# Kernel tuning notes

Measured on AMD Instinct MI355X. Metric: run time of the kernel, lower is better.

## Reference

```python
import math
import jax
import jax.numpy as jnp
from jax import lax

D_MODEL = 1024
BATCH = 8
SEQ = 4096
DEPTH = 4

GRID_W = 64
CTX_LEN = 256
D_MIX = D_MODEL
D_S5 = D_MIX // 2
S5_GROUP = 16
S5_GROUPS = D_S5 // S5_GROUP
S5_STATE = 64
D_LRU = D_MIX - D_S5
LRU_HEADS = 8
LRU_HEAD_DIM = D_LRU // LRU_HEADS
CONV_W = 4
CONV_LEFT = CONV_W // 2
LRU_C = 8.0
D_IN = D_S5 + 2 * D_LRU
D_FF = -(-(8 * D_MODEL) // (3 * 256)) * 256
N_DIR = 2
EPS = 1e-6


def rms_norm(x, g):
    xf = x.astype(jnp.float32)
    var = jnp.mean(xf * xf, axis=-1, keepdims=True)
    return (xf * lax.rsqrt(var + EPS)).astype(x.dtype) * g


def adaln(cond, w, b):
    m = (jax.nn.silu(cond) @ w + b)[..., None, :]
    return jnp.split(m, 6, axis=-1)


def to_col_major(t, rows):
    b, l, ch = t.shape
    return t.reshape(b, rows, GRID_W, ch).transpose(0, 2, 1, 3).reshape(b, l, ch)


def from_col_major(t, rows):
    b, l, ch = t.shape
    return t.reshape(b, GRID_W, rows, ch).transpose(0, 2, 1, 3).reshape(b, l, ch)


def _real_combine(left, right):
    a1, b1 = left
    a2, b2 = right
    return a1 * a2, a2 * b1 + b2


def _cplx_combine(left, right):
    ar1, ai1, br1, bi1 = left
    ar2, ai2, br2, bi2 = right
    return (ar2 * ar1 - ai2 * ai1,
            ar2 * ai1 + ai2 * ar1,
            ar2 * br1 - ai2 * bi1 + br2,
            ar2 * bi1 + ai2 * br1 + bi2)


def linear_scan(a, b, h0, reverse):
    if h0 is not None:
        edge = -1 if reverse else 0
        b = b.at[:, edge].add(a[:, edge] * h0)
    _, h = lax.associative_scan(_real_combine, (a, b), axis=1, reverse=reverse)
    return h


def s5_discretise(a_re, a_im, log_dt, b_re, b_im):
    dt = jnp.exp(log_dt)[:, None]
    mag = jnp.exp(a_re * dt)
    ab_re = mag * jnp.cos(a_im * dt)
    ab_im = mag * jnp.sin(a_im * dt)
    den = a_re * a_re + a_im * a_im
    nr = ab_re - 1.0
    f_re = (nr * a_re + ab_im * a_im) / den
    f_im = (ab_im * a_re - nr * a_im) / den
    bb_re = f_re[..., None] * b_re - f_im[..., None] * b_im
    bb_im = f_re[..., None] * b_im + f_im[..., None] * b_re
    return ab_re, ab_im, bb_re, bb_im


def s5_scan(u, disc, s0, reverse):
    ab_re, ab_im, bb_re, bb_im = disc
    b, l, _ = u.shape
    ug = u.reshape(b, l, S5_GROUPS, S5_GROUP)
    x_re = jnp.einsum('blgp,gnp->blgn', ug, bb_re)
    x_im = jnp.einsum('blgp,gnp->blgn', ug, bb_im)
    if s0 is not None:
        edge = -1 if reverse else 0
        s0_re, s0_im = s0
        x_re = x_re.at[:, edge].add(ab_re * s0_re - ab_im * s0_im)
        x_im = x_im.at[:, edge].add(ab_re * s0_im + ab_im * s0_re)
    a_re = jnp.broadcast_to(ab_re, (1, l) + ab_re.shape)
    a_im = jnp.broadcast_to(ab_im, (1, l) + ab_im.shape)
    _, _, s_re, s_im = lax.associative_scan(_cplx_combine, (a_re, a_im, x_re, x_im), axis=1, reverse=reverse)
    return s_re, s_im


def s5_readout(s_re, s_im, c_re, c_im):
    y = jnp.einsum('blgn,gpn->blgp', s_re, c_re) - jnp.einsum('blgn,gpn->blgp', s_im, c_im)
    b, l = y.shape[:2]
    return y.reshape(b, l, D_S5)


def s5_glu(y, w_glu, b_glu):
    y = jax.nn.gelu(y)
    return y * jax.nn.sigmoid(y @ w_glu + b_glu)


def centred_depthwise_conv(x, w, b):
    l = x.shape[1]
    xp = jnp.pad(x, ((0, 0), (CONV_LEFT, CONV_W - 1 - CONV_LEFT), (0, 0)))
    out = xp[:, 0:l] * w[0]
    for k in range(1, CONV_W):
        out = out + xp[:, k:k + l] * w[k]
    return out + b


def block_diag(x, w, b):
    xh = x.reshape(x.shape[:-1] + (LRU_HEADS, LRU_HEAD_DIM))
    return jnp.einsum('blhi,hij->blhj', xh, w).reshape(x.shape) + b


def rglru_coeffs(x, w_rg, b_rg, w_ig, b_ig, lam):
    r = jax.nn.sigmoid(block_diag(x, w_rg, b_rg))
    i = jax.nn.sigmoid(block_diag(x, w_ig, b_ig))
    log_a = -LRU_C * r * jax.nn.softplus(-lam)
    a = jnp.exp(log_a)
    mult = jnp.sqrt(-jnp.expm1(2.0 * log_a))
    return a, mult * (i * x)


def hybrid_mixer(h_lat, h_ctx, rows, need_ctx, w_in,
                 s5_a_re, s5_a_im, s5_log_dt, s5_b_re, s5_b_im, s5_c_re, s5_c_im, s5_d, s5_w_glu, s5_b_glu,
                 lru_conv_w, lru_conv_b, lru_w_rg, lru_b_rg, lru_w_ig, lru_b_ig, lru_lambda, w_out):
    split = [D_S5, D_S5 + D_LRU]
    u_lat, xr_lat, gr_lat = jnp.split(h_lat @ w_in, split, axis=-1)
    u_ctx, xr_ctx, gr_ctx = jnp.split(h_ctx @ w_in, split, axis=-1)

    ys_lat, ys_ctx = [s5_d * u_lat], [s5_d * u_ctx]
    for d, reverse in enumerate((False, True)):
        disc = s5_discretise(s5_a_re[d], s5_a_im[d], s5_log_dt[d], s5_b_re[d], s5_b_im[d])
        edge = 0 if reverse else -1
        sc_re, sc_im = s5_scan(u_ctx, disc, None, reverse)
        sl_re, sl_im = s5_scan(u_lat, disc, (sc_re[:, edge], sc_im[:, edge]), reverse)
        ys_lat.append(s5_readout(sl_re, sl_im, s5_c_re[d], s5_c_im[d]))
        if need_ctx:
            ys_ctx.append(s5_readout(sc_re, sc_im, s5_c_re[d], s5_c_im[d]))
    y_s5_lat = s5_glu(ys_lat[0] + ys_lat[1] + ys_lat[2], s5_w_glu, s5_b_glu)

    xc_lat = centred_depthwise_conv(to_col_major(xr_lat, rows), lru_conv_w, lru_conv_b)
    xc_ctx = centred_depthwise_conv(xr_ctx, lru_conv_w, lru_conv_b)
    hs_lat, hs_ctx = [], []
    for d, reverse in enumerate((False, True)):
        edge = 0 if reverse else -1
        a_c, b_c = rglru_coeffs(xc_ctx, lru_w_rg[d], lru_b_rg[d], lru_w_ig[d], lru_b_ig[d], lru_lambda[d])
        h_c = linear_scan(a_c, b_c, None, reverse)
        a_l, b_l = rglru_coeffs(xc_lat, lru_w_rg[d], lru_b_rg[d], lru_w_ig[d], lru_b_ig[d], lru_lambda[d])
        hs_lat.append(linear_scan(a_l, b_l, h_c[:, edge], reverse))
        hs_ctx.append(h_c)
    y_lru_lat = from_col_major(hs_lat[0] + hs_lat[1], rows) * jax.nn.gelu(gr_lat)
    out_lat = jnp.concatenate([y_s5_lat, y_lru_lat], axis=-1) @ w_out

    out_ctx = None
    if need_ctx:
        y_s5_ctx = s5_glu(ys_ctx[0] + ys_ctx[1] + ys_ctx[2], s5_w_glu, s5_b_glu)
        y_lru_ctx = (hs_ctx[0] + hs_ctx[1]) * jax.nn.gelu(gr_ctx)
        out_ctx = jnp.concatenate([y_s5_ctx, y_lru_ctx], axis=-1) @ w_out
    return out_lat, out_ctx


def swiglu(h, w_ffn_in, w_ffn_out):
    gate, up = jnp.split(h @ w_ffn_in, 2, axis=-1)
    return (jax.nn.silu(gate) * up) @ w_ffn_out


def setup_inputs(seed: int = 0) -> dict:
    key = jax.random.key(seed)
    ks = jax.random.split(key, 32)
    f32 = jnp.float32

    def nrm(k, shape, scale):
        return scale * jax.random.normal(k, shape, f32)

    L, G, N, P = DEPTH, S5_GROUPS, S5_STATE, S5_GROUP
    n_idx = jnp.arange(N, dtype=f32)
    a_pow_c = jax.random.uniform(ks[24], (L, N_DIR, D_LRU), f32, 0.9, 0.999)
    a0 = a_pow_c ** (1.0 / LRU_C)
    return {
        "x": nrm(ks[0], (BATCH, SEQ, D_MODEL), 1.0),
        "c": nrm(ks[1], (BATCH, D_MODEL), 1.0),
        "ctx": nrm(ks[2], (BATCH, CTX_LEN, D_MODEL), 1.0),
        "c_ctx": nrm(ks[3], (D_MODEL,), 1.0),
        "w_ada": nrm(ks[4], (L, D_MODEL, 6 * D_MODEL), D_MODEL ** -0.5),
        "b_ada": nrm(ks[5], (L, 6 * D_MODEL), 0.02),
        "norm_gains": 1.0 + nrm(ks[6], (L, 4, D_MODEL), 0.05),
        "w_in": nrm(ks[7], (L, D_MODEL, D_IN), D_MODEL ** -0.5),
        "s5_a_re": -0.5 + nrm(ks[8], (L, N_DIR, G, N), 0.01),
        "s5_a_im": math.pi * n_idx + nrm(ks[9], (L, N_DIR, G, N), 0.01),
        "s5_log_dt": jax.random.uniform(ks[10], (L, N_DIR, G), f32, math.log(1e-3), math.log(1e-1)),
        "s5_b_re": nrm(ks[11], (L, N_DIR, G, N, P), (2 * P) ** -0.5),
        "s5_b_im": nrm(ks[12], (L, N_DIR, G, N, P), (2 * P) ** -0.5),
        "s5_c_re": nrm(ks[13], (L, N_DIR, G, P, N), (2 * N) ** -0.5),
        "s5_c_im": nrm(ks[14], (L, N_DIR, G, P, N), (2 * N) ** -0.5),
        "s5_d": nrm(ks[15], (L, D_S5), 1.0),
        "s5_w_glu": nrm(ks[16], (L, D_S5, D_S5), D_S5 ** -0.5),
        "s5_b_glu": nrm(ks[17], (L, D_S5), 0.01),
        "lru_conv_w": nrm(ks[18], (L, CONV_W, D_LRU), CONV_W ** -0.5),
        "lru_conv_b": nrm(ks[19], (L, D_LRU), 0.01),
        "lru_w_rg": nrm(ks[20], (L, N_DIR, LRU_HEADS, LRU_HEAD_DIM, LRU_HEAD_DIM), LRU_HEAD_DIM ** -0.5),
        "lru_b_rg": nrm(ks[21], (L, N_DIR, D_LRU), 0.01),
        "lru_w_ig": nrm(ks[22], (L, N_DIR, LRU_HEADS, LRU_HEAD_DIM, LRU_HEAD_DIM), LRU_HEAD_DIM ** -0.5),
        "lru_b_ig": nrm(ks[23], (L, N_DIR, D_LRU), 0.01),
        "lru_lambda": jnp.log(a0) - jnp.log1p(-a0),
        "w_out": nrm(ks[25], (L, D_MIX, D_MODEL), D_MIX ** -0.5),
        "w_ffn_in": nrm(ks[26], (L, D_MODEL, 2 * D_FF), D_MODEL ** -0.5),
        "w_ffn_out": nrm(ks[27], (L, D_FF, D_MODEL), D_FF ** -0.5),
    }


def reference(x, c, ctx, c_ctx, w_ada, b_ada, norm_gains, w_in,
              s5_a_re, s5_a_im, s5_log_dt, s5_b_re, s5_b_im, s5_c_re, s5_c_im, s5_d, s5_w_glu, s5_b_glu,
              lru_conv_w, lru_conv_b, lru_w_rg, lru_b_rg, lru_w_ig, lru_b_ig, lru_lambda,
              w_out, w_ffn_in, w_ffn_out):
    rows = x.shape[1] // GRID_W
    for layer in range(DEPTH):
        need_ctx = layer < DEPTH - 1
        g_pre_mix, g_post_mix, g_pre_ffn, g_post_ffn = norm_gains[layer]
        sh1, sc1, gt1, sh2, sc2, gt2 = adaln(c, w_ada[layer], b_ada[layer])
        csh1, csc1, cgt1, csh2, csc2, cgt2 = adaln(c_ctx, w_ada[layer], b_ada[layer])

        h_lat = rms_norm(x, g_pre_mix) * (1.0 + sc1) + sh1
        h_ctx = rms_norm(ctx, g_pre_mix) * (1.0 + csc1) + csh1
        out_lat, out_ctx = hybrid_mixer(
            h_lat, h_ctx, rows, need_ctx, w_in[layer],
            s5_a_re[layer], s5_a_im[layer], s5_log_dt[layer], s5_b_re[layer], s5_b_im[layer],
            s5_c_re[layer], s5_c_im[layer], s5_d[layer], s5_w_glu[layer], s5_b_glu[layer],
            lru_conv_w[layer], lru_conv_b[layer], lru_w_rg[layer], lru_b_rg[layer],
            lru_w_ig[layer], lru_b_ig[layer], lru_lambda[layer], w_out[layer])
        x = x + gt1 * rms_norm(out_lat, g_post_mix)

        f_lat = swiglu(rms_norm(x, g_pre_ffn) * (1.0 + sc2) + sh2, w_ffn_in[layer], w_ffn_out[layer])
        x = x + gt2 * rms_norm(f_lat, g_post_ffn)

        if need_ctx:
            ctx = ctx + cgt1 * rms_norm(out_ctx, g_post_mix)
            f_ctx = swiglu(rms_norm(ctx, g_pre_ffn) * (1.0 + csc2) + csh2, w_ffn_in[layer], w_ffn_out[layer])
            ctx = ctx + cgt2 * rms_norm(f_ctx, g_post_ffn)
    return x
```

## Files before the change

kernel.hip:

```cpp
#include <hip/hip_runtime.h>
#include <hip/hip_cooperative_groups.h>
#include <cstdio>
namespace cg = cooperative_groups;

#define LAS __attribute__((address_space(3)))
#ifndef PM
#define PM 65535
#endif
#ifndef REP_LRU
#define REP_LRU 1
#endif
#ifndef REP_P0
#define REP_P0 1
#endif
#ifndef REP_CARRY
#define REP_CARRY 1
#endif
#ifndef REP_GEMM
#define REP_GEMM 1
#endif
typedef unsigned short bf16_t;
typedef short bf16x8 __attribute__((ext_vector_type(8)));
typedef float f32x4 __attribute__((ext_vector_type(4)));
typedef unsigned u32x4 __attribute__((ext_vector_type(4)));
typedef float f32x2 __attribute__((ext_vector_type(2)));

constexpr int D = 1024, NB = 8, SEQ = 4096, DEPTH = 4, CTXL = 256, POS = CTXL + SEQ, MTOK = NB * POS;
constexpr int DS5 = 512, NG = 32, DLRU = 512, NH = 8, DIN = 1536, DFF = 2816;
constexpr int TS = 32, SCH = POS / TS, MS = NB * SCH, MSP = 1280, K3 = 768, K1 = 512;
constexpr int LCH = 68;
constexpr float EPS = 1e-6f;
constexpr int LDS_BYTES = 147456;

constexpr size_t WS_CTXR = 0;
constexpr size_t WS_MOD = WS_CTXR + (size_t)NB * CTXL * D * 4;
constexpr size_t WS_WL = WS_MOD + 4 * 9 * 6144 * 4;
constexpr size_t WL_IN = 0, WL_GLU = WL_IN + 3145728, WL_OUT = WL_GLU + 524288, WL_FI = WL_OUT + 2097152, WL_FO = WL_FI + 11534336, WL_LRU = WL_FO + 5767168, WL_SIZE = WL_LRU + 262144;
constexpr size_t WS_BT3 = WS_WL + 4 * WL_SIZE;
constexpr size_t WS_BT1 = WS_BT3 + 25165824;
constexpr size_t WS_AT = WS_BT1 + 8388608;
constexpr size_t WS_BIG = WS_AT + 32768;
constexpr size_t WS_US5 = WS_BIG;
constexpr size_t WS_XG = WS_US5 + 62914560;
constexpr size_t WS_HLOC = WS_XG + 71303168;
constexpr size_t WS_Y1 = WS_HLOC + 35651584;
constexpr size_t BIG_SIZE = 205520896;
constexpr size_t WS_AFF = WS_BIG;
constexpr size_t WS_R2 = WS_BIG + BIG_SIZE;
constexpr size_t WS_R3 = WS_R2 + 71303168;
constexpr size_t WS_ROWSS = WS_R3 + 71303168;
constexpr size_t WS_LAGG = WS_ROWSS + 2228224;
constexpr size_t WS_LHIN = WS_LAGG + 4456448;
constexpr size_t WS_BAR = WS_LHIN + 2228224;
constexpr size_t WS_END = WS_BAR + 16384;

struct Args { const float* in[28]; float* out; unsigned char* ws; };
typedef const Args __attribute__((address_space(4)))* KArgP;
__device__ __forceinline__ KArgP kargs() { KArgP p = (KArgP)__builtin_amdgcn_kernarg_segment_ptr(); asm volatile("" : "+s"(p)); return p; }
__device__ __forceinline__ int fresh_tid() { int t = threadIdx.x; asm volatile("" : "+v"(t)); return t; }
__device__ __forceinline__ int fresh_bid() { int t = blockIdx.x; asm volatile("" : "+s"(t)); return t; }
__device__ __forceinline__ unsigned char* fresh_ws() { unsigned char* w = kargs()->ws; asm volatile("" : "+s"(w)); return w; }

__device__ __forceinline__ f32x2 mk2(float x, float y) { f32x2 r; r.x = x; r.y = y; return r; }
__device__ __forceinline__ unsigned cvt_pk_bf16(float lo, float hi) { unsigned r; asm("v_cvt_pk_bf16_f32 %0, %1, %2" : "=v"(r) : "v"(lo), "v"(hi)); return r; }
__device__ __forceinline__ float bf_lo(unsigned w) { return __uint_as_float(w << 16); }
__device__ __forceinline__ float bf_hi(unsigned w) { return __uint_as_float(w & 0xffff0000u); }
__device__ __forceinline__ float sigmoidf_(float x) { return __frcp_rn(1.0f + __expf(-x)); }
__device__ __forceinline__ float gelu_tanh(float x) { const float u = 1.5957691216057308f * (x + 0.044715f * x * x * x); return x * __frcp_rn(1.0f + __expf(-u)); }
__device__ __forceinline__ float siluf_(float x) { return x * __frcp_rn(1.0f + __expf(-x)); }

constexpr int BM = 256, BK = 64, HALF = 128, HTB = HALF * BK * 2, NXCD = 8, WGM = 8;
__device__ __forceinline__ int lds_byte(int r, int c) { const int st = (r >> 4) * 2 + (c >> 5), rr = r & 15, cc = c & 31, ob = rr * 64 + cc * 2; return st * 1024 + (ob ^ (((ob >> 9) & 1) << 5)); }
__device__ __forceinline__ void stage_rc(int b, int& R, int& C) { const int st = b / 1024, sb = b % 1024, swz = sb ^ (((sb >> 9) & 1) << 5); R = (st >> 1) * 16 + swz / 64; C = (st & 1) * 32 + (swz % 64) / 2; }
__device__ __forceinline__ int perm32(int rho) { const int n = rho >> 4, i = rho & 15; return 8 * (i >> 2) + 4 * n + (i & 3); }

struct Unit { const char* A; const char* B; int pm, pn, g; };

struct PlainOrder {
    const char* A; const char* B; size_t tA, tB; int nM, nN, nwg, G, c;
    __device__ void init(const void* A_, int lda, const void* B_, int ldb, int M, int N, int G_, int c_) {
        A = (const char*)A_; B = (const char*)B_; tA = (size_t)BM * lda * 2; tB = (size_t)BM * ldb * 2; nM = M / BM; nN = N / BM; nwg = nM * nN; G = G_; c = c_; }
    __device__ __forceinline__ bool next(int i, Unit& u) const {
        const long L = (long)i * G + c; if (L >= nwg) return false;
        int wgid = (int)L; { const int q = nwg / NXCD, r = nwg % NXCD, xcd = wgid % NXCD, off = wgid / NXCD; wgid = (xcd < r ? xcd * (q + 1) : r * (q + 1) + (xcd - r) * q) + off; }
        const int nig = WGM * nN, gid = wgid / nig, fm = gid * WGM, gsz = (nM - fm) < WGM ? (nM - fm) : WGM;
        u.pm = fm + ((wgid % nig) % gsz); u.pn = (wgid % nig) / gsz; u.g = 0;
        u.A = A + (size_t)u.pm * tA; u.B = B + (size_t)u.pn * tB; return true;
    }
};
struct BatchOrder {
    const char* A; const char* B; size_t tA, tB, gA, gB; int nM, nN, total, G, c;
    __device__ void init(const void* A_, int lda, size_t gA_, const void* B_, int ldb, size_t gB_, int nM_, int nN_, int ng, int G_, int c_) {
        A = (const char*)A_; B = (const char*)B_; tA = (size_t)BM * lda * 2; tB = (size_t)BM * ldb * 2; gA = gA_; gB = gB_; nM = nM_; nN = nN_; total = nM_ * nN_ * ng; G = G_; c = c_; }
    __device__ __forceinline__ bool next(int i, Unit& u) const {
        const long L = (long)i * G + c; if (L >= total) return false;
        const int per = nM * nN, g = (int)L / per, r = (int)L % per; u.g = g; u.pn = r / nM; u.pm = r % nM;
        u.A = A + (size_t)g * gA + (size_t)u.pm * tA; u.B = B + (size_t)g * gB + (size_t)u.pn * tB; return true;
    }
};

template <class Epi, class Sched>
__device__ __forceinline__ void gemm_phase(LAS unsigned char* lds, const int lda, const int ldb, const int K, const Sched& S, const Epi& E) {
    int tid_ = threadIdx.x; asm volatile("" : "+v"(tid_));
    const int tid = tid_, wid = __builtin_amdgcn_readfirstlane(tid >> 6), lane = tid & 63, wr = wid >> 2, wc = wid & 3, fr = lane & 15, fq = lane >> 4;
    const int nt = K / BK;
    unsigned voffA[2], voffB[2];
// ... 373 lines not shown
    const bool from_input = (MODE == 0) || (MODE == 1 && layer == 0);
    for (int R = gw; R < MTOK; R += GW) {
        const int b = R / POS, pos = R % POS; const bool isctx = pos < CTXL; const int cb = isctx ? 8 : b;
        const float* xsrc; float* xdst;
        if (isctx) { const size_t o = ((size_t)b * CTXL + pos) * D; xdst = (float*)(ws + WS_CTXR) + o; xsrc = from_input ? a->in[2] + o : xdst; }
        else { const size_t o = ((size_t)b * SEQ + (pos - CTXL)) * D; xdst = a->out + o; xsrc = from_input ? a->in[0] + o : xdst; }
        float x[16];
#pragma unroll
        for (int i = 0; i < 2; ++i) { const int c0 = lane * 8 + 512 * i; const f32x4 p = *(const f32x4*)(xsrc + c0), q = *(const f32x4*)(xsrc + c0 + 4);
            x[8 * i + 0] = p[0]; x[8 * i + 1] = p[1]; x[8 * i + 2] = p[2]; x[8 * i + 3] = p[3]; x[8 * i + 4] = q[0]; x[8 * i + 5] = q[1]; x[8 * i + 6] = q[2]; x[8 * i + 7] = q[3]; }
        if (MODE != 0) {
            const float* rs = (const float*)(ws + WS_ROWSS) + (size_t)R * 16;
            const f32x4 r0 = *(const f32x4*)rs, r1 = *(const f32x4*)(rs + 4), r2 = *(const f32x4*)(rs + 8), r3 = *(const f32x4*)(rs + 12);
            const float ss = ((r0[0] + r0[1]) + (r0[2] + r0[3])) + ((r1[0] + r1[1]) + (r1[2] + r1[3])) + ((r2[0] + r2[1]) + (r2[2] + r2[3])) + ((r3[0] + r3[1]) + (r3[2] + r3[3]));
            const float rstd = rsqrtf(ss * (1.0f / 1024.0f) + EPS);
            const bf16_t* o = (const bf16_t*)(ws + WS_R3) + (size_t)R * D;
            const float* gate = mod + ((size_t)layer * 9 + cb) * 6144 + (MODE == 1 ? 2 : 5) * 1024;
            const float* gpost = gains + ((size_t)layer * 4 + (MODE == 1 ? 1 : 3)) * 1024;
#pragma unroll
            for (int i = 0; i < 2; ++i) { const int c0 = lane * 8 + 512 * i; const u32x4 ov = *(const u32x4*)(o + c0);
                const float of[8] = {bf_lo(ov.x), bf_hi(ov.x), bf_lo(ov.y), bf_hi(ov.y), bf_lo(ov.z), bf_hi(ov.z), bf_lo(ov.w), bf_hi(ov.w)};
                const f32x4 g0 = *(const f32x4*)(gate + c0), g1 = *(const f32x4*)(gate + c0 + 4), p0 = *(const f32x4*)(gpost + c0), p1 = *(const f32x4*)(gpost + c0 + 4);
#pragma unroll
                for (int e = 0; e < 4; ++e) { x[8 * i + e] += g0[e] * ((of[e] * rstd) * p0[e]); x[8 * i + 4 + e] += g1[e] * ((of[4 + e] * rstd) * p1[e]); }
                *(f32x4*)(xdst + c0) = (f32x4){x[8 * i], x[8 * i + 1], x[8 * i + 2], x[8 * i + 3]}; *(f32x4*)(xdst + c0 + 4) = (f32x4){x[8 * i + 4], x[8 * i + 5], x[8 * i + 6], x[8 * i + 7]}; }
        }
        if (MODE == 2 && layer == DEPTH - 1) continue;
        float s2 = 0.f;
#pragma unroll
        for (int e = 0; e < 16; ++e) s2 += x[e] * x[e];
#pragma unroll
        for (int off = 32; off >= 1; off >>= 1) s2 += __shfl_xor(s2, off);
        const float rstd2 = rsqrtf(s2 * (1.0f / 1024.0f) + EPS);
        const int ln = MODE == 2 ? layer + 1 : layer;
        const float* gpre = gains + ((size_t)ln * 4 + (MODE == 1 ? 2 : 0)) * 1024;
        const float* shp = mod + ((size_t)ln * 9 + cb) * 6144 + (MODE == 1 ? 3 : 0) * 1024;
        const float* scp = shp + 1024;
        bf16_t* h = (bf16_t*)(ws + WS_R2) + (size_t)R * D;
#pragma unroll
        for (int i = 0; i < 2; ++i) { const int c0 = lane * 8 + 512 * i; float hv[8];
            const f32x4 g0 = *(const f32x4*)(gpre + c0), g1 = *(const f32x4*)(gpre + c0 + 4), s0 = *(const f32x4*)(shp + c0), s1 = *(const f32x4*)(shp + c0 + 4), c0v = *(const f32x4*)(scp + c0), c1v = *(const f32x4*)(scp + c0 + 4);
#pragma unroll
            for (int e = 0; e < 4; ++e) { hv[e] = ((x[8 * i + e] * rstd2) * g0[e]) * (1.f + c0v[e]) + s0[e]; hv[4 + e] = ((x[8 * i + 4 + e] * rstd2) * g1[e]) * (1.f + c1v[e]) + s1[e]; }
            u32x4 w; w.x = cvt_pk_bf16(hv[0], hv[1]); w.y = cvt_pk_bf16(hv[2], hv[3]); w.z = cvt_pk_bf16(hv[4], hv[5]); w.w = cvt_pk_bf16(hv[6], hv[7]);
            *(u32x4*)(h + c0) = w; }
    }
}

__device__ __forceinline__ int lru_tok(int b, int cl, int j) {
    if (cl < 4) { const int p = cl * 64 + j; return (p >= 0 && p < CTXL) ? b * POS + p : -1; }
    const int jj = (cl - 4) * 64 + j; if (jj < 0 || jj >= SEQ) return -1;
    return b * POS + CTXL + (jj & 63) * 64 + (jj >> 6);
}
template <int MODE>
__device__ void lru_unit(KArgP a, unsigned char* ws, LAS unsigned char* lds, int layer, int b, int cl, int head) {
    const int tid = fresh_tid(), lane = tid & 63, wv = tid >> 6;
    LAS float* xr_s = (LAS float*)lds;
    LAS float* xcf = (LAS float*)(lds + 17408);
    LAS bf16_t* xcb = (LAS bf16_t*)(lds + 33792);
    LAS f32x2* ab = (LAS f32x2*)(lds + 43008);
    LAS f32x2* sagg = (LAS f32x2*)(lds + 108544);
    const bf16_t* xg = (const bf16_t*)(ws + WS_XG);
    for (int idx = tid; idx < 67 * 8; idx += 512) {
        const int pi = idx >> 3, c8 = (idx & 7) * 8, tok = lru_tok(b, cl, pi - 2);
        u32x4 v = (u32x4){0u, 0u, 0u, 0u};
        if (tok >= 0) v = *(const u32x4*)(xg + (size_t)tok * 1024 + head * 64 + c8);
        LAS float* dp = xr_s + pi * 64 + c8;
        dp[0] = bf_lo(v.x); dp[1] = bf_hi(v.x); dp[2] = bf_lo(v.y); dp[3] = bf_hi(v.y); dp[4] = bf_lo(v.z); dp[5] = bf_hi(v.z); dp[6] = bf_lo(v.w); dp[7] = bf_hi(v.w);
    }
    __syncthreads();
    {
        const int t = tid >> 3, c8 = (tid & 7) * 8;
        const float* cw = a->in[18] + (size_t)layer * 4 * 512 + head * 64 + c8;
        const float* cbias = a->in[19] + layer * 512 + head * 64 + c8;
#pragma unroll
        for (int e = 0; e < 8; ++e) {
            float v = cbias[e];
#pragma unroll
            for (int k = 0; k < 4; ++k) v += cw[k * 512 + e] * xr_s[(t + k) * 64 + c8 + e];
            xcf[t * 64 + c8 + e] = v;
            xcb[t * 72 + c8 + e] = (bf16_t)(cvt_pk_bf16(v, 0.f) & 0xffffu);
        }
    }
    __syncthreads();
    {
        const int d = wv >> 2, cb = wv & 3, fr = lane & 15, fq = lane >> 4;
        const bf16_t* Wl = (const bf16_t*)(ws + WS_WL + (size_t)layer * WL_SIZE + WL_LRU) + (size_t)head * 256 * 64;
        bf16x8 Bf[2][2], Af[4][2];
#pragma unroll
        for (int gt = 0; gt < 2; ++gt)
#pragma unroll
            for (int ks = 0; ks < 2; ++ks) Bf[gt][ks] = *(const bf16x8*)(Wl + (size_t)((d * 2 + gt) * 64 + cb * 16 + fr) * 64 + ks * 32 + fq * 8);
#pragma unroll
        for (int m = 0; m < 4; ++m)
#pragma unroll
            for (int ks = 0; ks < 2; ++ks) Af[m][ks] = *(const LAS bf16x8*)(xcb + (16 * m + fr) * 72 + ks * 32 + fq * 8);
        f32x4 acc[2][4];
#pragma unroll
        for (int gt = 0; gt < 2; ++gt)
#pragma unroll
            for (int m = 0; m < 4; ++m) { acc[gt][m] = (f32x4){0.f, 0.f, 0.f, 0.f};
#pragma unroll
                for (int ks = 0; ks < 2; ++ks) acc[gt][m] = __builtin_amdgcn_mfma_f32_16x16x32_bf16(Af[m][ks], Bf[gt][ks], acc[gt][m], 0, 0, 0); }
        const int ch = cb * 16 + fr, hc = head * 64 + ch, pidx = (layer * 2 + d) * 512 + hc;
        const float brg = a->in[21][pidx], big = a->in[23][pidx], lam = a->in[24][pidx];
        const float ex = __expf(-lam);
        const float sp = ex < 0.1f ? ex * (1.f - ex * (0.5f - ex * (0.33333333f - ex * 0.25f))) : __logf(1.f + ex);
#pragma unroll
        for (int m = 0; m < 4; ++m)
#pragma unroll
            for (int rg = 0; rg < 4; ++rg) {
                const int t = 16 * m + 4 * fq + rg;
                const float r = sigmoidf_(acc[0][m][rg] + brg), ig = sigmoidf_(acc[1][m][rg] + big);
                const float la = -8.0f * r * sp, av = __expf(la), z = 2.f * la;
                const float om = z > -0.3f ? -z * (1.f + 0.5f * z * (1.f + 0.33333333f * z * (1.f + 0.25f * z * (1.f + 0.2f * z * (1.f + 0.16666667f * z))))) : 1.f - __expf(z);
                const float bv = sqrtf(om) * ig * xcf[t * 64 + ch];
                ab[(d * 64 + t) * 64 + ch] = mk2(av, bv);
            }
    }
    __syncthreads();
    const int seg = tid >> 7, d2 = (tid >> 6) & 1, ch2 = tid & 63;
    {
        float A = 1.f, H = 0.f;
#pragma unroll
        for (int q = 0; q < 16; ++q) { const int t = seg * 16 + (d2 ? 15 - q : q); const f32x2 v = ab[(d2 * 64 + t) * 64 + ch2]; H = v.x * H + v.y; A *= v.x; }
        sagg[(seg * 2 + d2) * 64 + ch2] = mk2(A, H);
    }
    __syncthreads();
    const size_t gidx = ((size_t)(b * LCH + cl) * 2 + d2) * 512 + head * 64 + ch2;
    if (MODE == 0) {
        if (seg == 0) {
            float A = 1.f, H = 0.f;
#pragma unroll
            for (int s = 0; s < 4; ++s) { const f32x2 v = sagg[((d2 ? 3 - s : s) * 2 + d2) * 64 + ch2]; H = v.x * H + v.y; A *= v.x; }
            ((f32x2*)(ws + WS_LAGG))[gidx] = mk2(A, H);
        }
    } else {
        float H = ((const float*)(ws + WS_LHIN))[gidx];
        if (d2 == 0) { for (int s = 0; s < seg; ++s) { const f32x2 v = sagg[(s * 2) * 64 + ch2]; H = v.x * H + v.y; } }
        else { for (int s = 3; s > seg; --s) { const f32x2 v = sagg[(s * 2 + 1) * 64 + ch2]; H = v.x * H + v.y; } }
#pragma unroll
        for (int q = 0; q < 16; ++q) { const int t = seg * 16 + (d2 ? 15 - q : q); const f32x2 v = ab[(d2 * 64 + t) * 64 + ch2]; H = v.x * H + v.y; ab[(d2 * 64 + t) * 64 + ch2].y = H; }
        __syncthreads();
        const int t = tid >> 3, c8 = (tid & 7) * 8, tok = lru_tok(b, cl, t);
        const u32x4 gv = *(const u32x4*)(xg + (size_t)tok * 1024 + 512 + head * 64 + c8);
        const float gr[8] = {bf_lo(gv.x), bf_hi(gv.x), bf_lo(gv.y), bf_hi(gv.y), bf_lo(gv.z), bf_hi(gv.z), bf_lo(gv.w), bf_hi(gv.w)};
        float o[8];
#pragma unroll
        for (int e = 0; e < 8; ++e) o[e] = (ab[t * 64 + c8 + e].y + ab[(64 + t) * 64 + c8 + e].y) * gelu_tanh(gr[e]);
        u32x4 w; w.x = cvt_pk_bf16(o[0], o[1]); w.y = cvt_pk_bf16(o[2], o[3]); w.z = cvt_pk_bf16(o[4], o[5]); w.w = cvt_pk_bf16(o[6], o[7]);
        *(u32x4*)((bf16_t*)(ws + WS_R2) + (size_t)tok * 1024 + 512 + head * 64 + c8) = w;
    }
    __syncthreads();
}
template <int MODE>
__device__ void phase_lru(KArgP a, unsigned char* ws, LAS unsigned char* lds, int layer) {
    for (int U = (int)(gridDim.x - 1 - fresh_bid()); U < NB * LCH * NH; U += gridDim.x) {
        const int head = U & 7, bc = U >> 3; lru_unit<MODE>(a, ws, lds, layer, bc / LCH, bc % LCH, head);
    }
}

__device__ void phase_carry(unsigned char* ws) {
    const int tid = fresh_tid(), bid = fresh_bid();
    const int lane = tid & 63, wid = tid >> 6;
    for (int item = wid * gridDim.x + bid; item < 640; item += 8 * gridDim.x) {
        if (item < 512) {
            const int g = item >> 4, b = (item >> 1) & 7, d = item & 1, n = lane;
            const f32x2 aT = ((const f32x2*)(ws + WS_AT))[(g * 2 + d) * 64 + n];
            const f32x2* hl = (const f32x2*)(ws + WS_HLOC) + ((size_t)(g * MS + b * SCH) * 256 + d * 128 + 2 * n) / 2;
            unsigned* hin = (unsigned*)(ws + WS_US5) + ((size_t)(g * MSP + b * SCH) * K3 + 512 + d * 128 + 2 * n) / 2;
            float hr = 0.f, hi = 0.f;
            for (int ib = 0; ib < SCH / 8; ++ib) {
                f32x2 L[8];
#pragma unroll
                for (int e = 0; e < 8; ++e) { const int i = ib * 8 + e, c = d == 0 ? i : (i < 8 ? 7 - i : 143 - i); L[e] = hl[(size_t)c * 128]; }
#pragma unroll
                for (int e = 0; e < 8; ++e) { const int i = ib * 8 + e, c = d == 0 ? i : (i < 8 ? 7 - i : 143 - i);
                    hin[(size_t)c * (K3 / 2)] = cvt_pk_bf16(hr, hi);
                    const float nr = aT.x * hr - aT.y * hi + L[e].x, ni = aT.x * hi + aT.y * hr + L[e].y; hr = nr; hi = ni; }
            }
        } else {
            const int tl = (item - 512) * 64 + lane, b = tl >> 10, d = (tl >> 9) & 1, ch = tl & 511;
            const f32x2* ag = (const f32x2*)(ws + WS_LAGG) + ((size_t)b * LCH * 2 + d) * 512 + ch;
            float* hin = (float*)(ws + WS_LHIN) + ((size_t)b * LCH * 2 + d) * 512 + ch;
            float H = 0.f;
            for (int ib = 0; ib < LCH / 4; ++ib) {
                f32x2 L[4];
#pragma unroll
                for (int e = 0; e < 4; ++e) { const int i = ib * 4 + e, cl = d == 0 ? i : (i < 4 ? 3 - i : 71 - i); L[e] = ag[(size_t)cl * 1024]; }
#pragma unroll
                for (int e = 0; e < 4; ++e) { const int i = ib * 4 + e, cl = d == 0 ? i : (i < 4 ? 3 - i : 71 - i); hin[(size_t)cl * 1024] = H; H = L[e].x * H + L[e].y; }
            }
        }
    }
}

#define XB_TMO      128
#define XB_XCNT(j)  (256  + 64 * (j))
#define XB_XSUB(j)  (1280 + 64 * (j))
#define XB_XGEN(j)  (2304 + 64 * (j))
#define XB_TOP      3328
#define XB_TOPGEN   3392
#define XCD_BAR_WORDS 3456
#define XB_SPIN_CAP (1u << 22)
__device__ __forceinline__ unsigned xb_ld(unsigned* p)              { return __hip_atomic_load(p, __ATOMIC_RELAXED, __HIP_MEMORY_SCOPE_AGENT); }
__device__ __forceinline__ unsigned xb_add(unsigned* p, unsigned v) { return __hip_atomic_fetch_add(p, v, __ATOMIC_RELAXED, __HIP_MEMORY_SCOPE_AGENT); }
__device__ __forceinline__ unsigned xb_xcc_id() { return (unsigned)__builtin_amdgcn_s_getreg((3 << 11) | 20) & 0xFu; }
#define XB_SPIN(cond, bar) do { unsigned _sp = 0; while (cond) { __builtin_amdgcn_s_sleep(1); \
    if ((++_sp & 255u) == 0u) { if (xb_ld(&(bar)[XB_TMO])) break; if (_sp > XB_SPIN_CAP) { atomicAdd(&(bar)[XB_TMO], 1u); break; } } } } while (0)
__device__ __forceinline__ void xcd_barrier_complete(unsigned* bar, unsigned x, unsigned& nloc, unsigned& nx) {
    const unsigned G = gridDim.x * gridDim.y * gridDim.z;
// ... 29 lines not shown
            xb_add(&bar[XB_XGEN(x)], 1u);
            asm volatile("s_waitcnt vmcnt(0)" ::: "memory");
        } else {
            XB_SPIN(xb_ld(&bar[XB_XGEN(x)]) == gen, bar);
            __builtin_amdgcn_fence(__ATOMIC_ACQUIRE, "agent");
            asm volatile("s_waitcnt vmcnt(0)" ::: "memory");
        }
    }
    __syncthreads();
}

__global__ void __launch_bounds__(512, 2) mega(Args a_unused) {
    extern __shared__ __attribute__((aligned(16))) unsigned char lds_raw[];
    LAS unsigned char* lds = (LAS unsigned char*)lds_raw;
    cg::grid_group grid = cg::this_grid();
    const int G = gridDim.x, c = blockIdx.x;
    volatile LAS unsigned* bst = (volatile LAS unsigned*)(lds + (LDS_BYTES - 16));
    unsigned* const gbar = (unsigned*)(kargs()->ws + WS_BAR);
    if (threadIdx.x == 0) { bst[0] = 0u; bst[1] = 0u; (void)xb_add(&gbar[XB_XCNT(xb_xcc_id())], 1u); }
    __syncthreads();
#define GSYNC() xcd_barrier(gbar, bst)
#define PH_BEGIN KArgP a = kargs(); unsigned char* ws = fresh_ws(); (void)a; (void)ws;

#if PM & 1
    for (int rep = 0; rep < REP_P0; ++rep) {
    { PH_BEGIN for (int g = c; g < NG; g += G) s5tab_group(a, ws, lds, 0, g); }
#endif
#if PM & 2
    { PH_BEGIN phase_mod(a, ws, lds); }
#endif
#if PM & 4
    { PH_BEGIN phase_wconv(a, ws, lds); }
#endif
    }
    grid.sync();
#if PM & 8
    { PH_BEGIN phase_norm<0>(a, ws, 0); }
#endif
    GSYNC();

#pragma unroll 1
    for (int l = 0; l < DEPTH; ++l) {
#if PM & 16
        for (int rep = 0; rep < REP_GEMM; ++rep) { PH_BEGIN unsigned char* wl = ws + WS_WL + (size_t)l * WL_SIZE;
          PlainOrder S; S.init(ws + WS_R2, 1024, wl + WL_IN, 1024, MTOK, DIN, G, c); EpiIn E{(bf16_t*)(ws + WS_US5), (bf16_t*)(ws + WS_XG)};
          gemm_phase<EpiIn, PlainOrder>(lds, 1024, 1024, 1024, S, E); }
#endif
        GSYNC();
#if PM & 32
        for (int rep = 0; rep < REP_GEMM; ++rep) { PH_BEGIN BatchOrder S; S.init(ws + WS_US5, K3, (size_t)MSP * K3 * 2, ws + WS_BT1, K1, (size_t)256 * K1 * 2, MSP / BM, 1, NG, G, c); EpiHloc E{(float*)(ws + WS_HLOC)};
          gemm_phase<EpiHloc, BatchOrder>(lds, K3, K1, K1, S, E); }
#endif
#if PM & 2048
        for (int rep = 0; rep < REP_LRU; ++rep) { PH_BEGIN phase_lru<0>(a, ws, lds, l); }
#endif
        GSYNC();
#if PM & 8192
        for (int rep = 0; rep < REP_CARRY; ++rep) { PH_BEGIN phase_carry(ws); }
#endif
        GSYNC();
#if PM & 64
        for (int rep = 0; rep < REP_GEMM; ++rep) { PH_BEGIN BatchOrder S; S.init(ws + WS_US5, K3, (size_t)MSP * K3 * 2, ws + WS_BT3, K3, (size_t)512 * K3 * 2, MSP / BM, 2, NG, G, c); EpiY1 E{(bf16_t*)(ws + WS_Y1)};
          gemm_phase<EpiY1, BatchOrder>(lds, K3, K3, K3, S, E); }
#endif
#if PM & 4096
        for (int rep = 0; rep < REP_LRU; ++rep) { PH_BEGIN phase_lru<1>(a, ws, lds, l); }
#endif
        GSYNC();
#if PM & 128
        for (int rep = 0; rep < REP_GEMM; ++rep) { PH_BEGIN unsigned char* wl = ws + WS_WL + (size_t)l * WL_SIZE;
          PlainOrder S; S.init(ws + WS_Y1, 512, wl + WL_GLU, 512, MTOK, 512, G, c); EpiGlu E{(const bf16_t*)(ws + WS_Y1), (bf16_t*)(ws + WS_R2), a->in[17] + l * 512};
          gemm_phase<EpiGlu, PlainOrder>(lds, 512, 512, 512, S, E); }
#endif
        GSYNC();
#if PM & 256
        for (int rep = 0; rep < REP_GEMM; ++rep) { PH_BEGIN unsigned char* wl = ws + WS_WL + (size_t)l * WL_SIZE;
          PlainOrder S; S.init(ws + WS_R2, 1024, wl + WL_OUT, 1024, MTOK, 1024, G, c); EpiOut E{(bf16_t*)(ws + WS_R3), (float*)(ws + WS_ROWSS)};
          gemm_phase<EpiOut, PlainOrder>(lds, 1024, 1024, 1024, S, E); }
#endif
        GSYNC();
#if PM & 1
        { PH_BEGIN if (l + 1 < DEPTH) for (int g = c; g < NG; g += G) s5tab_group(a, ws, lds, l + 1, g); }
#endif
#if PM & 16384
        { PH_BEGIN phase_norm<1>(a, ws, l); }
#endif
        GSYNC();
#if PM & 512
        for (int rep = 0; rep < REP_GEMM; ++rep) { PH_BEGIN unsigned char* wl = ws + WS_WL + (size_t)l * WL_SIZE;
          PlainOrder S; S.init(ws + WS_R2, 1024, wl + WL_FI, 1024, MTOK, 2 * DFF, G, c); EpiFfn E{(bf16_t*)(ws + WS_AFF)};
          gemm_phase<EpiFfn, PlainOrder>(lds, 1024, 1024, 1024, S, E); }
#endif
        GSYNC();
#if PM & 1024
        for (int rep = 0; rep < REP_GEMM; ++rep) { PH_BEGIN unsigned char* wl = ws + WS_WL + (size_t)l * WL_SIZE;
          PlainOrder S; S.init(ws + WS_AFF, DFF, wl + WL_FO, DFF, MTOK, 1024, G, c); EpiOut E{(bf16_t*)(ws + WS_R3), (float*)(ws + WS_ROWSS)};
          gemm_phase<EpiOut, PlainOrder>(lds, DFF, DFF, DFF, S, E); }
#endif
        GSYNC();
#if PM & 32768
        { PH_BEGIN phase_norm<2>(a, ws, l); }
#endif
        if (l + 1 < DEPTH) GSYNC();
    }
}

extern "C" void kernel_launch(void* const* d_in, const int* in_sizes, int n_in, void* d_out, int out_size, void* d_ws, size_t ws_size, hipStream_t stream) {
    static int grid = 0;
    if (grid == 0) {
        if (n_in != 28 || out_size != NB * SEQ * D || ws_size < WS_END) { fprintf(stderr, "kernel_launch: unexpected shapes (n_in %d, out %d, ws %zu, need %zu)\n", n_in, out_size, ws_size, (size_t)WS_END); grid = -1; return; }
        int dev = 0, cus = 0, per_cu = 0;
        hipGetDevice(&dev); hipDeviceGetAttribute(&cus, hipDeviceAttributeMultiprocessorCount, dev);
        if (hipFuncSetAttribute((const void*)mega, hipFuncAttributeMaxDynamicSharedMemorySize, LDS_BYTES) != hipSuccess) { fprintf(stderr, "kernel_launch: hipFuncSetAttribute failed\n"); grid = -1; return; }
        if (hipOccupancyMaxActiveBlocksPerMultiprocessor(&per_cu, (const void*)mega, 512, LDS_BYTES) != hipSuccess || per_cu < 1) { fprintf(stderr, "kernel_launch: occupancy query says %d\n", per_cu); per_cu = 1; }
        (void)hipGetLastError();
        grid = cus * 1;
        if (grid <= 0) grid = 256;
    }
    if (grid < 0) return;
// ... 9 lines not shown
```

Baseline: 6.884 ms.

## Run RG-LRU scan once and apply carry-in via stored propagators in a light finalize pass

The RG-LRU chunk work used to run twice: once to produce chunk aggregates, then again after the carry phase to rescan with the incoming state. Now a single pass computes local scans with zero initial state and writes the gated local output and the gated cumulative decay products for both directions. A new elementwise finalize pass adds the carry-in state times the stored propagators. The scan itself moves from an LDS serial scan into registers with wave shuffles, and the next unit's inputs are prefetched while the current one computes. In exchange it adds two extra bf16 buffers of global traffic and rounds the propagators to bf16.

```diff
diff --git a/kernel.hip b/kernel.hip
--- a/kernel.hip
+++ b/kernel.hip
@@ -51,7 +51,9 @@
 constexpr size_t WS_ROWSS = WS_R3 + 71303168;
 constexpr size_t WS_LAGG = WS_ROWSS + 2228224;
 constexpr size_t WS_LHIN = WS_LAGG + 4456448;
-constexpr size_t WS_BAR = WS_LHIN + 2228224;
+constexpr size_t WS_YL = WS_R3, WS_GPF = WS_R3 + 35651584;
+constexpr size_t WS_GPR = WS_LHIN + 2228224;
+constexpr size_t WS_BAR = WS_GPR + 35651584;
 constexpr size_t WS_END = WS_BAR + 16384;
 
 struct Args { const float* in[28]; float* out; unsigned char* ws; };
@@ -531,111 +533,158 @@
     const int jj = (cl - 4) * 64 + j; if (jj < 0 || jj >= SEQ) return -1;
     return b * POS + CTXL + (jj & 63) * 64 + (jj >> 6);
 }
-template <int MODE>
-__device__ void lru_unit(KArgP a, unsigned char* ws, LAS unsigned char* lds, int layer, int b, int cl, int head) {
-    const int tid = fresh_tid(), lane = tid & 63, wv = tid >> 6;
+template <int D>
+__device__ __forceinline__ void lru_epi_scan(const f32x4 (&acc)[2][4], float brg, float big, float sp, const LAS float* xcf, LAS float* Hs, LAS float* Ps, int ch, int fq, int lane, float& Atot, float& Htot) {
+    float hl[4][4], pl[4][4];
+    float cA = 1.f, cH = 0.f;
+#pragma unroll
+    for (int mi = 0; mi < 4; ++mi) {
+        const int m = D ? 3 - mi : mi;
+        float av[4], bv[4];
+#pragma unroll
+        for (int rg = 0; rg < 4; ++rg) {
+            const int t = 16 * m + 4 * fq + rg;
+            const float r = sigmoidf_(acc[0][m][rg] + brg), ig = sigmoidf_(acc[1][m][rg] + big);
+            const float la = -8.0f * r * sp, z = 2.f * la;
+            av[rg] = __expf(la);
+            const float om = z > -0.3f ? -z * (1.f + 0.5f * z * (1.f + 0.33333333f * z * (1.f + 0.25f * z * (1.f + 0.2f * z * (1.f + 0.16666667f * z))))) : 1.f - __expf(z);
+            bv[rg] = sqrtf(om) * ig * xcf[t * 64 + ch];
+        }
+        float H = 0.f, P = 1.f;
+#pragma unroll
+        for (int qi = 0; qi < 4; ++qi) { const int rg = D ? 3 - qi : qi; H = av[rg] * H + bv[rg]; P *= av[rg]; hl[m][rg] = H; pl[m][rg] = P; }
+        float A = P, Hh = H;
+        { const float A1 = __shfl(A, D ? lane + 16 : lane - 16), H1 = __shfl(Hh, D ? lane + 16 : lane - 16); const bool ok = D ? (fq <= 2) : (fq >= 1); if (ok) { Hh = A * H1 + Hh; A = A1 * A; } }
+        { const float A2 = __shfl(A, D ? lane + 32 : lane - 32), H2 = __shfl(Hh, D ? lane + 32 : lane - 32); const bool ok = D ? (fq <= 1) : (fq >= 2); if (ok) { Hh = A * H2 + Hh; A = A2 * A; } }
+        float Ae = __shfl(A, D ? lane + 16 : lane - 16), He = __shfl(Hh, D ? lane + 16 : lane - 16);
+        if (D ? (fq == 3) : (fq == 0)) { Ae = 1.f; He = 0.f; }
+        const float At = __shfl(A, (lane & 15) + (D ? 0 : 48)), Ht = __shfl(Hh, (lane & 15) + (D ? 0 : 48));
+        const float Pin = cA * Ae, Hin = Ae * cH + He;
+#pragma unroll
+        for (int rg = 0; rg < 4; ++rg) { hl[m][rg] += pl[m][rg] * Hin; pl[m][rg] *= Pin; }
+        cH = At * cH + Ht; cA *= At;
+    }
+    Atot = cA; Htot = cH;
+#pragma unroll
+    for (int m = 0; m < 4; ++m)
+#pragma unroll
+        for (int rg = 0; rg < 4; ++rg) { const int t = 16 * m + 4 * fq + rg; Hs[t * 68 + ch] = hl[m][rg]; Ps[t * 68 + ch] = pl[m][rg]; }
+}
+__device__ __forceinline__ void lru_prefetch(const bf16_t* xg, int U, int tid, u32x4& p0, u32x4& p1, u32x4& pg) {
+    const int head = U & 7, bc = U >> 3, b = bc / LCH, cl = bc % LCH;
+    const int c8 = (tid & 7) * 8;
+    { const int tok = lru_tok(b, cl, (tid >> 3) - 2); p0 = (u32x4){0u, 0u, 0u, 0u}; if (tok >= 0) p0 = *(const u32x4*)(xg + (size_t)tok * 1024 + head * 64 + c8); }
+    p1 = (u32x4){0u, 0u, 0u, 0u};
+    if (tid < 24) { const int tok = lru_tok(b, cl, 64 + (tid >> 3) - 2); if (tok >= 0) p1 = *(const u32x4*)(xg + (size_t)tok * 1024 + head * 64 + c8); }
+    { const int tok = lru_tok(b, cl, tid >> 3); pg = *(const u32x4*)(xg + (size_t)tok * 1024 + 512 + head * 64 + c8); }
+}
+__device__ void phase_lru(KArgP a, unsigned char* ws, LAS unsigned char* lds, int layer) {
+    const int tid = fresh_tid(), lane = tid & 63, wv = tid >> 6, bid = fresh_bid();
     LAS float* xr_s = (LAS float*)lds;
     LAS float* xcf = (LAS float*)(lds + 17408);
     LAS bf16_t* xcb = (LAS bf16_t*)(lds + 33792);
-    LAS f32x2* ab = (LAS f32x2*)(lds + 43008);
-    LAS f32x2* sagg = (LAS f32x2*)(lds + 108544);
+    LAS float* Hs = (LAS float*)(lds + 43008);
+    LAS float* Ps = (LAS float*)(lds + 77824);
     const bf16_t* xg = (const bf16_t*)(ws + WS_XG);
-    for (int idx = tid; idx < 67 * 8; idx += 512) {
-        const int pi = idx >> 3, c8 = (idx & 7) * 8, tok = lru_tok(b, cl, pi - 2);
-        u32x4 v = (u32x4){0u, 0u, 0u, 0u};
-        if (tok >= 0) v = *(const u32x4*)(xg + (size_t)tok * 1024 + head * 64 + c8);
-        LAS float* dp = xr_s + pi * 64 + c8;
-        dp[0] = bf_lo(v.x); dp[1] = bf_hi(v.x); dp[2] = bf_lo(v.y); dp[3] = bf_hi(v.y); dp[4] = bf_lo(v.z); dp[5] = bf_hi(v.z); dp[6] = bf_lo(v.w); dp[7] = bf_hi(v.w);
-    }
-    __syncthreads();
-    {
-        const int t = tid >> 3, c8 = (tid & 7) * 8;
-        const float* cw = a->in[18] + (size_t)layer * 4 * 512 + head * 64 + c8;
-        const float* cbias = a->in[19] + layer * 512 + head * 64 + c8;
+    const int total = NB * LCH * NH;
+    const int t_ = tid >> 3, c8 = (tid & 7) * 8;
+    const int d = wv >> 2, cbk = wv & 3, fr = lane & 15, fq = lane >> 4, ch = cbk * 16 + fr;
+    int cur_head = -1;
+    float cw[4][8], cbias[8], brg = 0.f, big = 0.f, sp = 0.f;
+    bf16x8 Bf[2][2];
+    u32x4 p0, p1, pg;
+    int U = (int)gridDim.x - 1 - bid;
+    if (U < total) lru_prefetch(xg, U, tid, p0, p1, pg);
+    while (U < total) {
+        const int head = U & 7, bc = U >> 3, b = bc / LCH, cl = bc % LCH;
+        if (head != cur_head) {
+            cur_head = head;
+#pragma unroll
+            for (int k = 0; k < 4; ++k) { const float* p = a->in[18] + ((size_t)layer * 4 + k) * 512 + head * 64 + c8; const f32x4 u0 = *(const f32x4*)p, u1 = *(const f32x4*)(p + 4);
+                cw[k][0] = u0[0]; cw[k][1] = u0[1]; cw[k][2] = u0[2]; cw[k][3] = u0[3]; cw[k][4] = u1[0]; cw[k][5] = u1[1]; cw[k][6] = u1[2]; cw[k][7] = u1[3]; }
+            { const float* p = a->in[19] + layer * 512 + head * 64 + c8; const f32x4 u0 = *(const f32x4*)p, u1 = *(const f32x4*)(p + 4);
+                cbias[0] = u0[0]; cbias[1] = u0[1]; cbias[2] = u0[2]; cbias[3] = u0[3]; cbias[4] = u1[0]; cbias[5] = u1[1]; cbias[6] = u1[2]; cbias[7] = u1[3]; }
+            const bf16_t* Wl = (const bf16_t*)(ws + WS_WL + (size_t)layer * WL_SIZE + WL_LRU) + (size_t)head * 256 * 64;
+#pragma unroll
+            for (int gt = 0; gt < 2; ++gt)
+#pragma unroll
+                for (int ks = 0; ks < 2; ++ks) Bf[gt][ks] = *(const bf16x8*)(Wl + (size_t)((d * 2 + gt) * 64 + ch) * 64 + ks * 32 + fq * 8);
+            const int pidx = (layer * 2 + d) * 512 + head * 64 + ch;
+            brg = a->in[21][pidx]; big = a->in[23][pidx];
+            const float ex = __expf(-a->in[24][pidx]);
+            sp = ex < 0.1f ? ex * (1.f - ex * (0.5f - ex * (0.33333333f - ex * 0.25f))) : __logf(1.f + ex);
+        }
+        { LAS float* dp = xr_s + t_ * 64 + c8;
+          dp[0] = bf_lo(p0.x); dp[1] = bf_hi(p0.x); dp[2] = bf_lo(p0.y); dp[3] = bf_hi(p0.y); dp[4] = bf_lo(p0.z); dp[5] = bf_hi(p0.z); dp[6] = bf_lo(p0.w); dp[7] = bf_hi(p0.w);
+          if (tid < 24) { LAS float* dq = xr_s + (64 + t_) * 64 + c8;
+            dq[0] = bf_lo(p1.x); dq[1] = bf_hi(p1.x); dq[2] = bf_lo(p1.y); dq[3] = bf_hi(p1.y); dq[4] = bf_lo(p1.z); dq[5] = bf_hi(p1.z); dq[6] = bf_lo(p1.w); dq[7] = bf_hi(p1.w); } }
+        const u32x4 gv = pg;
+        __syncthreads();
+        const int Un = U + (int)gridDim.x;
+        if (Un < total) lru_prefetch(xg, Un, tid, p0, p1, pg);
 #pragma unroll
         for (int e = 0; e < 8; ++e) {
             float v = cbias[e];
 #pragma unroll
-            for (int k = 0; k < 4; ++k) v += cw[k * 512 + e] * xr_s[(t + k) * 64 + c8 + e];
-            xcf[t * 64 + c8 + e] = v;
-            xcb[t * 72 + c8 + e] = (bf16_t)(cvt_pk_bf16(v, 0.f) & 0xffffu);
-        }
-    }
-    __syncthreads();
-    {
-        const int d = wv >> 2, cb = wv & 3, fr = lane & 15, fq = lane >> 4;
-        const bf16_t* Wl = (const bf16_t*)(ws + WS_WL + (size_t)layer * WL_SIZE + WL_LRU) + (size_t)head * 256 * 64;
-        bf16x8 Bf[2][2], Af[4][2];
-#pragma unroll
-        for (int gt = 0; gt < 2; ++gt)
-#pragma unroll
-            for (int ks = 0; ks < 2; ++ks) Bf[gt][ks] = *(const bf16x8*)(Wl + (size_t)((d * 2 + gt) * 64 + cb * 16 + fr) * 64 + ks * 32 + fq * 8);
-#pragma unroll
-        for (int m = 0; m < 4; ++m)
-#pragma unroll
-            for (int ks = 0; ks < 2; ++ks) Af[m][ks] = *(const LAS bf16x8*)(xcb + (16 * m + fr) * 72 + ks * 32 + fq * 8);
-        f32x4 acc[2][4];
-#pragma unroll
-        for (int gt = 0; gt < 2; ++gt)
-#pragma unroll
-            for (int m = 0; m < 4; ++m) { acc[gt][m] = (f32x4){0.f, 0.f, 0.f, 0.f};
-#pragma unroll
-                for (int ks = 0; ks < 2; ++ks) acc[gt][m] = __builtin_amdgcn_mfma_f32_16x16x32_bf16(Af[m][ks], Bf[gt][ks], acc[gt][m], 0, 0, 0); }
-        const int ch = cb * 16 + fr, hc = head * 64 + ch, pidx = (layer * 2 + d) * 512 + hc;
-        const float brg = a->in[21][pidx], big = a->in[23][pidx], lam = a->in[24][pidx];
-        const float ex = __expf(-lam);
-        const float sp = ex < 0.1f ? ex * (1.f - ex * (0.5f - ex * (0.33333333f - ex * 0.25f))) : __logf(1.f + ex);
-#pragma unroll
-        for (int m = 0; m < 4; ++m)
-#pragma unroll
-            for (int rg = 0; rg < 4; ++rg) {
-                const int t = 16 * m + 4 * fq + rg;
-                const float r = sigmoidf_(acc[0][m][rg] + brg), ig = sigmoidf_(acc[1][m][rg] + big);
-                const float la = -8.0f * r * sp, av = __expf(la), z = 2.f * la;
-                const float om = z > -0.3f ? -z * (1.f + 0.5f * z * (1.f + 0.33333333f * z * (1.f + 0.25f * z * (1.f + 0.2f * z * (1.f + 0.16666667f * z))))) : 1.f - __expf(z);
-                const float bv = sqrtf(om) * ig * xcf[t * 64 + ch];
-                ab[(d * 64 + t) * 64 + ch] = mk2(av, bv);
-            }
-    }
-    __syncthreads();
-    const int seg = tid >> 7, d2 = (tid >> 6) & 1, ch2 = tid & 63;
-    {
-        float A = 1.f, H = 0.f;
-#pragma unroll
-        for (int q = 0; q < 16; ++q) { const int t = seg * 16 + (d2 ? 15 - q : q); const f32x2 v = ab[(d2 * 64 + t) * 64 + ch2]; H = v.x * H + v.y; A *= v.x; }
-        sagg[(seg * 2 + d2) * 64 + ch2] = mk2(A, H);
-    }
-    __syncthreads();
-    const size_t gidx = ((size_t)(b * LCH + cl) * 2 + d2) * 512 + head * 64 + ch2;
-    if (MODE == 0) {
-        if (seg == 0) {
-            float A = 1.f, H = 0.f;
-#pragma unroll
-            for (int s = 0; s < 4; ++s) { const f32x2 v = sagg[((d2 ? 3 - s : s) * 2 + d2) * 64 + ch2]; H = v.x * H + v.y; A *= v.x; }
-            ((f32x2*)(ws + WS_LAGG))[gidx] = mk2(A, H);
-        }
-    } else {
-        float H = ((const float*)(ws + WS_LHIN))[gidx];
-        if (d2 == 0) { for (int s = 0; s < seg; ++s) { const f32x2 v = sagg[(s * 2) * 64 + ch2]; H = v.x * H + v.y; } }
-        else { for (int s = 3; s > seg; --s) { const f32x2 v = sagg[(s * 2 + 1) * 64 + ch2]; H = v.x * H + v.y; } }
-#pragma unroll
-        for (int q = 0; q < 16; ++q) { const int t = seg * 16 + (d2 ? 15 - q : q); const f32x2 v = ab[(d2 * 64 + t) * 64 + ch2]; H = v.x * H + v.y; ab[(d2 * 64 + t) * 64 + ch2].y = H; }
+            for (int k = 0; k < 4; ++k) v += cw[k][e] * xr_s[(t_ + k) * 64 + c8 + e];
+            xcf[t_ * 64 + c8 + e] = v;
+            xcb[t_ * 72 + c8 + e] = (bf16_t)(cvt_pk_bf16(v, 0.f) & 0xffffu);
+        }
         __syncthreads();
-        const int t = tid >> 3, c8 = (tid & 7) * 8, tok = lru_tok(b, cl, t);
-        const u32x4 gv = *(const u32x4*)(xg + (size_t)tok * 1024 + 512 + head * 64 + c8);
-        const float gr[8] = {bf_lo(gv.x), bf_hi(gv.x), bf_lo(gv.y), bf_hi(gv.y), bf_lo(gv.z), bf_hi(gv.z), bf_lo(gv.w), bf_hi(gv.w)};
-        float o[8];
-#pragma unroll
-        for (int e = 0; e < 8; ++e) o[e] = (ab[t * 64 + c8 + e].y + ab[(64 + t) * 64 + c8 + e].y) * gelu_tanh(gr[e]);
-        u32x4 w; w.x = cvt_pk_bf16(o[0], o[1]); w.y = cvt_pk_bf16(o[2], o[3]); w.z = cvt_pk_bf16(o[4], o[5]); w.w = cvt_pk_bf16(o[6], o[7]);
-        *(u32x4*)((bf16_t*)(ws + WS_R2) + (size_t)tok * 1024 + 512 + head * 64 + c8) = w;
-    }
-    __syncthreads();
-}
-template <int MODE>
-__device__ void phase_lru(KArgP a, unsigned char* ws, LAS unsigned char* lds, int layer) {
-    for (int U = (int)(gridDim.x - 1 - fresh_bid()); U < NB * LCH * NH; U += gridDim.x) {
-        const int head = U & 7, bc = U >> 3; lru_unit<MODE>(a, ws, lds, layer, bc / LCH, bc % LCH, head);
+        {
+            bf16x8 Af[4][2];
+#pragma unroll
+            for (int m = 0; m < 4; ++m)
+#pragma unroll
+                for (int ks = 0; ks < 2; ++ks) Af[m][ks] = *(const LAS bf16x8*)(xcb + (16 * m + fr) * 72 + ks * 32 + fq * 8);
+            f32x4 acc[2][4];
+#pragma unroll
+            for (int gt = 0; gt < 2; ++gt)
+#pragma unroll
+                for (int m = 0; m < 4; ++m) { acc[gt][m] = (f32x4){0.f, 0.f, 0.f, 0.f};
+#pragma unroll
+                    for (int ks = 0; ks < 2; ++ks) acc[gt][m] = __builtin_amdgcn_mfma_f32_16x16x32_bf16(Af[m][ks], Bf[gt][ks], acc[gt][m], 0, 0, 0); }
+            float At, Ht;
+            if (d == 0) lru_epi_scan<0>(acc, brg, big, sp, xcf, Hs, Ps, ch, fq, lane, At, Ht);
+            else lru_epi_scan<1>(acc, brg, big, sp, xcf, Hs + 64 * 68, Ps + 64 * 68, ch, fq, lane, At, Ht);
+            if (fq == 0) ((f32x2*)(ws + WS_LAGG))[((size_t)(b * LCH + cl) * 2 + d) * 512 + head * 64 + ch] = mk2(At, Ht);
+        }
+        __syncthreads();
+        {
+            const int tok = lru_tok(b, cl, t_);
+            const float gr[8] = {bf_lo(gv.x), bf_hi(gv.x), bf_lo(gv.y), bf_hi(gv.y), bf_lo(gv.z), bf_hi(gv.z), bf_lo(gv.w), bf_hi(gv.w)};
+            float yl[8], gf[8], gb[8];
+#pragma unroll
+            for (int e = 0; e < 8; ++e) { const float gate = gelu_tanh(gr[e]); const int o = t_ * 68 + c8 + e;
+                yl[e] = (Hs[o] + Hs[64 * 68 + o]) * gate; gf[e] = Ps[o] * gate; gb[e] = Ps[64 * 68 + o] * gate; }
+            const size_t off = (size_t)tok * 512 + head * 64 + c8;
+            u32x4 w; w.x = cvt_pk_bf16(yl[0], yl[1]); w.y = cvt_pk_bf16(yl[2], yl[3]); w.z = cvt_pk_bf16(yl[4], yl[5]); w.w = cvt_pk_bf16(yl[6], yl[7]);
+            *(u32x4*)((bf16_t*)(ws + WS_YL) + off) = w;
+            w.x = cvt_pk_bf16(gf[0], gf[1]); w.y = cvt_pk_bf16(gf[2], gf[3]); w.z = cvt_pk_bf16(gf[4], gf[5]); w.w = cvt_pk_bf16(gf[6], gf[7]);
+            *(u32x4*)((bf16_t*)(ws + WS_GPF) + off) = w;
+            w.x = cvt_pk_bf16(gb[0], gb[1]); w.y = cvt_pk_bf16(gb[2], gb[3]); w.z = cvt_pk_bf16(gb[4], gb[5]); w.w = cvt_pk_bf16(gb[6], gb[7]);
+            *(u32x4*)((bf16_t*)(ws + WS_GPR) + off) = w;
+        }
+        U = Un;
+    }
+    __syncthreads();
+}
+__device__ void phase_lru_fin(unsigned char* ws) {
+    const int tid = fresh_tid(), bid = fresh_bid();
+    const float* lh = (const float*)(ws + WS_LHIN);
+    for (int item = bid * 512 + tid; item < MTOK * 64; item += (int)gridDim.x * 512) {
+        const int tok = item >> 6, c8 = (item & 63) * 8, b = tok / POS, pos = tok % POS;
+        const int cl = pos < CTXL ? (pos >> 6) : 4 + ((pos - CTXL) & 63);
+        const size_t off = (size_t)tok * 512 + c8;
+        const u32x4 yv = *(const u32x4*)((const bf16_t*)(ws + WS_YL) + off), fv = *(const u32x4*)((const bf16_t*)(ws + WS_GPF) + off), rv = *(const u32x4*)((const bf16_t*)(ws + WS_GPR) + off);
+        const float* hf = lh + ((size_t)(b * LCH + cl) * 2) * 512 + c8; const float* hr = hf + 512;
+        const f32x4 f0 = *(const f32x4*)hf, f1 = *(const f32x4*)(hf + 4), r0 = *(const f32x4*)hr, r1 = *(const f32x4*)(hr + 4);
+        u32x4 w;
+        w.x = cvt_pk_bf16(bf_lo(yv.x) + bf_lo(fv.x) * f0[0] + bf_lo(rv.x) * r0[0], bf_hi(yv.x) + bf_hi(fv.x) * f0[1] + bf_hi(rv.x) * r0[1]);
+        w.y = cvt_pk_bf16(bf_lo(yv.y) + bf_lo(fv.y) * f0[2] + bf_lo(rv.y) * r0[2], bf_hi(yv.y) + bf_hi(fv.y) * f0[3] + bf_hi(rv.y) * r0[3]);
+        w.z = cvt_pk_bf16(bf_lo(yv.z) + bf_lo(fv.z) * f1[0] + bf_lo(rv.z) * r1[0], bf_hi(yv.z) + bf_hi(fv.z) * f1[1] + bf_hi(rv.z) * r1[1]);
+        w.w = cvt_pk_bf16(bf_lo(yv.w) + bf_lo(fv.w) * f1[2] + bf_lo(rv.w) * r1[2], bf_hi(yv.w) + bf_hi(fv.w) * f1[3] + bf_hi(rv.w) * r1[3]);
+        *(u32x4*)((bf16_t*)(ws + WS_R2) + (size_t)tok * 1024 + 512 + c8) = w;
     }
 }
 
@@ -771,7 +820,7 @@
           gemm_phase<EpiHloc, BatchOrder>(lds, K3, K1, K1, S, E); }
 #endif
 #if PM & 2048
-        for (int rep = 0; rep < REP_LRU; ++rep) { PH_BEGIN phase_lru<0>(a, ws, lds, l); }
+        for (int rep = 0; rep < REP_LRU; ++rep) { PH_BEGIN phase_lru(a, ws, lds, l); }
 #endif
         GSYNC();
 #if PM & 8192
@@ -783,7 +832,7 @@
           gemm_phase<EpiY1, BatchOrder>(lds, K3, K3, K3, S, E); }
 #endif
 #if PM & 4096
-        for (int rep = 0; rep < REP_LRU; ++rep) { PH_BEGIN phase_lru<1>(a, ws, lds, l); }
+        for (int rep = 0; rep < REP_LRU; ++rep) { PH_BEGIN phase_lru_fin(ws); }
 #endif
         GSYNC();
 #if PM & 128
```

Result: faster. 6.289 ms (-8.6%).
